# Optimization experiments

Hardware: AMD Instinct MI355X
Metric: run time of the kernel (lower is better)

Reference implementation:

```python
"""Hybrid YOCO-style autoregressive decoder trunk (DEPTH layers, all mixers causal).

Layers 0 .. DEPTH//2-1 (mixer A): gated short convolution y = W_out(B * conv3(C * (W_in x))).
Layers DEPTH//2 .. DEPTH-1 (mixer B): native sparse attention with compressed-block,
selected-block (top-n, gathered) and sliding-window branches, merged by sigmoid gates.
All key/value-side quantities of mixer B (three K/V pairs, compressed block keys/values)
are computed ONCE from the residual stream after the last mixer-A layer and shared by
every mixer-B layer; each B layer owns its query / gate projection and output projection.
Every layer: half-step SwiGLU FFN, token mixer, half-step SwiGLU FFN (macaron); every
sub-layer is wrapped in sandwich RMSNorm and adaLN shift/scale/gate from c.
Positions: ALiBi linear penalties (no rotation) in all attention branches.

Inputs: x (BATCH, SEQ, D_MODEL), c (BATCH, D_MODEL), weights from setup_inputs().
Output: (BATCH, SEQ, D_MODEL).
"""
import jax
import jax.numpy as jnp
from jax import lax

D_MODEL = 1024
BATCH = 8
SEQ = 4096
DEPTH = 4

N_HEADS = 16
HEAD_DIM = D_MODEL // N_HEADS
N_KV_GROUPS = 4
HEADS_PER_GROUP = N_HEADS // N_KV_GROUPS
N_BRANCH = 3
CMP_LEN = 32
CMP_STRIDE = 16
CMP_HIDDEN = 4 * HEAD_DIM
SLC_LEN = 64
SLC_TOP_N = 16
WINDOW = 512
Q_BLOCK = 64
D_FF = 2816
CONV_WIDTH = 3
RMS_EPS = 1e-6
NEG_INF = -1e30
FORCE_SCORE = 1e30


def rms_norm(x, g):
    x32 = x.astype(jnp.float32)
    y = x32 * lax.rsqrt(jnp.mean(x32 * x32, axis=-1, keepdims=True) + RMS_EPS)
    return (y * g.astype(jnp.float32)).astype(x.dtype)


def masked_softmax(s, mask):
    s = jnp.where(mask, s, NEG_INF)
    m = jnp.max(s, axis=-1, keepdims=True)
    e = jnp.where(mask, jnp.exp(s - m), 0.0)
    return e / jnp.maximum(jnp.sum(e, axis=-1, keepdims=True), 1e-30)


def alibi_slopes():
    h = jnp.arange(1, N_HEADS + 1, dtype=jnp.float32)
    return jnp.exp2(-8.0 * h / N_HEADS).reshape(N_KV_GROUPS, HEADS_PER_GROUP)


def modulate_pre(x, g_pre, shift, scale):
    return rms_norm(x, g_pre) * (1.0 + scale[:, None, :]) + shift[:, None, :]


def gated_post_add(x, y, g_post, gate, weight):
    return x + weight * gate[:, None, :] * rms_norm(y, g_post)


def swiglu_ffn(h, w_in, w_out):
    g, u = jnp.split(h @ w_in, 2, axis=-1)
    return (jax.nn.silu(g) * u) @ w_out


def causal_shift(v, n):
    if n == 0:
        return v
    return jnp.pad(v[:, :-n], ((0, 0), (n, 0), (0, 0)))


def short_conv_mixer(h, w_in, conv_w, w_out):
    b_gate, c_gate, u = jnp.split(h @ w_in, 3, axis=-1)
    v = c_gate * u
    y = sum(conv_w[k] * causal_shift(v, CONV_WIDTH - 1 - k) for k in range(CONV_WIDTH))
    return (b_gate * y) @ w_out


def build_shared_kv(x, c, kv_norm_g, kv_ada_w, kv_ada_b, kv_w, cmp_pos, cmp_w1, cmp_w2):
    '''K/V side of every NSA branch, computed once from the residual stream x.'''
    B, S, _ = x.shape
    G, dh = N_KV_GROUPS, HEAD_DIM
    shift, scale = jnp.split(jax.nn.silu(c) @ kv_ada_w + kv_ada_b, 2, axis=-1)
    h = modulate_pre(x, kv_norm_g, shift, scale)
    kv = (h @ kv_w).reshape(B, S, N_BRANCH, 2, G, dh)
    kv = jnp.transpose(kv, (2, 3, 0, 4, 1, 5))
    n_cmp = (S - CMP_LEN) // CMP_STRIDE + 1
    tok = jnp.arange(n_cmp)[:, None] * CMP_STRIDE + jnp.arange(CMP_LEN)[None, :]
    blocks = kv[0][:, :, :, tok] + cmp_pos[:, None, None, None]
    blocks = blocks.reshape(2, B, G, n_cmp, CMP_LEN * dh)
    hid = jax.nn.gelu(jnp.einsum('kbgnf,kfh->kbgnh', blocks, cmp_w1))
    kv_cmp = jnp.einsum('kbgnh,khd->kbgnd', hid, cmp_w2)
    kv_slc = kv[1].reshape(2, B, G, S // SLC_LEN, SLC_LEN, dh)
    kv_win = jnp.pad(kv[2], ((0, 0), (0, 0), (0, 0), (WINDOW, 0), (0, 0)))
    return kv_cmp, kv_slc, kv_win


def nsa_mixer(h, kv_cmp, kv_slc, kv_win, w_in, w_out):
    B, S, _ = h.shape
    G, R, dh = N_KV_GROUPS, HEADS_PER_GROUP, HEAD_DIM
    f32 = jnp.float32
    proj = h @ w_in
    q = proj[..., :N_HEADS * dh].reshape(B, S, G, R, dh) * (dh ** -0.5)
    gates = jax.nn.sigmoid(proj[..., N_HEADS * dh:].astype(f32)).reshape(B, S, N_BRANCH, G, R)
    k_cmp, v_cmp = kv_cmp[0], kv_cmp[1]
    k_slc, v_slc = kv_slc[0], kv_slc[1]
    k_win, v_win = kv_win[0], kv_win[1]
    n_cmp = k_cmp.shape[2]
    n_slc = k_slc.shape[2]
    top_n = min(SLC_TOP_N, n_slc)
    cmp_start = jnp.arange(n_cmp) * CMP_STRIDE
    cmp_end = cmp_start + CMP_LEN - 1
    slc_start = jnp.arange(n_slc) * SLC_LEN
    overlap = ((cmp_start[:, None] < slc_start[None, :] + SLC_LEN)
               & (cmp_end[:, None] >= slc_start[None, :])).astype(f32)
    slopes = alibi_slopes()
    sl5 = slopes[None, :, :, None, None]
    bi = jnp.arange(B)[:, None, None, None]
    gi = jnp.arange(G)[None, :, None, None]
    blk = jnp.arange(n_slc)

    def attend_block(qi):
        q0 = qi * Q_BLOCK
        qb = lax.dynamic_slice_in_dim(q, q0, Q_BLOCK, axis=1)
        t = q0 + jnp.arange(Q_BLOCK)
        d_cmp = t[:, None] - cmp_end[None, :]
        s = jnp.einsum('bqgrd,bgnd->bgrqn', qb, k_cmp, preferred_element_type=f32)
        s = s - sl5 * d_cmp.astype(f32)
        p_cmp = masked_softmax(s, d_cmp >= 0)
        o_cmp = jnp.einsum('bgrqn,bgnd->bqgrd', p_cmp.astype(v_cmp.dtype), v_cmp)
        imp = jnp.einsum('bgrqn,nj->bgqj', p_cmp, overlap)
        cur = t // SLC_LEN
        forced = (blk[None, :] == 0) | (blk[None, :] == cur[:, None]) | (blk[None, :] == cur[:, None] - 1)
        future = slc_start[None, :] > t[:, None]
        imp = jnp.where(forced, FORCE_SCORE, jnp.where(future, NEG_INF, imp))
        _, idx = lax.top_k(imp, top_n)
        k_sel = k_slc[bi, gi, idx]
        v_sel = v_slc[bi, gi, idx]
        d_sel = t[None, None, :, None, None] - (idx[..., None] * SLC_LEN + jnp.arange(SLC_LEN))
        s = jnp.einsum('bqgrd,bgqnld->bgrqnl', qb, k_sel, preferred_element_type=f32)
        s = s - slopes[None, :, :, None, None, None] * d_sel[:, :, None].astype(f32)
        s = s.reshape(B, G, R, Q_BLOCK, top_n * SLC_LEN)
        m_sel = (d_sel >= 0)[:, :, None].reshape(B, G, 1, Q_BLOCK, top_n * SLC_LEN)
        p_sel = masked_softmax(s, m_sel).reshape(B, G, R, Q_BLOCK, top_n, SLC_LEN)
        o_sel = jnp.einsum('bgrqnl,bgqnld->bqgrd', p_sel.astype(v_sel.dtype), v_sel)
        kw = lax.dynamic_slice_in_dim(k_win, q0, WINDOW + Q_BLOCK, axis=2)
        vw = lax.dynamic_slice_in_dim(v_win, q0, WINDOW + Q_BLOCK, axis=2)
        spos = q0 - WINDOW + jnp.arange(WINDOW + Q_BLOCK)
        d_win = t[:, None] - spos[None, :]
        m_win = (d_win >= 0) & (d_win < WINDOW) & (spos[None, :] >= 0)
        s = jnp.einsum('bqgrd,bgkd->bgrqk', qb, kw, preferred_element_type=f32)
        s = s - sl5 * d_win.astype(f32)
        p_win = masked_softmax(s, m_win)
        o_win = jnp.einsum('bgrqk,bgkd->bqgrd', p_win.astype(vw.dtype), vw)
        g = lax.dynamic_slice_in_dim(gates, q0, Q_BLOCK, axis=1)
        o = (g[:, :, 0, :, :, None] * o_cmp.astype(f32)
             + g[:, :, 1, :, :, None] * o_sel.astype(f32)
             + g[:, :, 2, :, :, None] * o_win.astype(f32))
        return o.astype(h.dtype)

    o = lax.map(attend_block, jnp.arange(S // Q_BLOCK))
    o = jnp.moveaxis(o, 0, 1).reshape(B, S, N_HEADS * dh)
    return o @ w_out


def setup_inputs(seed: int = 0) -> dict:
    key = jax.random.key(seed)
    ks = jax.random.split(key, 20)
    f32 = jnp.float32
    D = D_MODEL
    n_a = DEPTH // 2
    n_b = DEPTH - n_a
    kv_cols = N_BRANCH * 2 * N_KV_GROUPS * HEAD_DIM

    def dense(k, shape, fan_in):
        return jax.random.normal(k, shape, f32) * fan_in ** -0.5

    def small(k, shape, s):
        return jax.random.normal(k, shape, f32) * s

    return {
        "x": jax.random.normal(ks[0], (BATCH, SEQ, D), f32),
        "c": jax.random.normal(ks[1], (BATCH, D), f32),
        "ada_w": dense(ks[2], (DEPTH, D, 9 * D), D),
        "ada_b": small(ks[3], (DEPTH, 9 * D), 0.01),
        "norm_g": 1.0 + small(ks[4], (DEPTH, 3, 2, D), 0.05),
        "ffn_w_in": dense(ks[5], (DEPTH, 2, D, 2 * D_FF), D),
        "ffn_w_out": dense(ks[6], (DEPTH, 2, D_FF, D), D_FF),
        "a_w_in": dense(ks[7], (n_a, D, 3 * D), D),
        "a_conv": dense(ks[8], (n_a, CONV_WIDTH, D), CONV_WIDTH),
        "a_w_out": dense(ks[9], (n_a, D, D), D),
        "kv_norm_g": 1.0 + small(ks[10], (D,), 0.05),
        "kv_ada_w": dense(ks[11], (D, 2 * D), D),
        "kv_ada_b": small(ks[12], (2 * D,), 0.01),
        "kv_w": dense(ks[13], (D, kv_cols), D),
        "cmp_pos": small(ks[14], (2, CMP_LEN, HEAD_DIM), 0.1),
        "cmp_w1": dense(ks[15], (2, CMP_LEN * HEAD_DIM, CMP_HIDDEN), CMP_LEN * HEAD_DIM),
        "cmp_w2": dense(ks[16], (2, CMP_HIDDEN, HEAD_DIM), CMP_HIDDEN),
        "b_w_in": dense(ks[17], (n_b, D, N_HEADS * HEAD_DIM + N_BRANCH * N_HEADS), D),
        "b_w_out": dense(ks[18], (n_b, N_HEADS * HEAD_DIM, D), N_HEADS * HEAD_DIM),
    }


def reference(x, c, ada_w, ada_b, norm_g, ffn_w_in, ffn_w_out, a_w_in, a_conv, a_w_out,
              kv_norm_g, kv_ada_w, kv_ada_b, kv_w, cmp_pos, cmp_w1, cmp_w2, b_w_in, b_w_out):
    B = x.shape[0]
    D = x.shape[-1]
    n_a = DEPTH // 2
    kv_cmp = kv_slc = kv_win = None
    for layer in range(DEPTH):
        if layer == n_a:
            kv_cmp, kv_slc, kv_win = build_shared_kv(
                x, c, kv_norm_g, kv_ada_w, kv_ada_b, kv_w, cmp_pos, cmp_w1, cmp_w2)
        mod = (jax.nn.silu(c) @ ada_w[layer] + ada_b[layer]).reshape(B, 3, 3, D)
        g = norm_g[layer]
        h = modulate_pre(x, g[0, 0], mod[:, 0, 0], mod[:, 0, 1])
        y = swiglu_ffn(h, ffn_w_in[layer, 0], ffn_w_out[layer, 0])
        x = gated_post_add(x, y, g[0, 1], mod[:, 0, 2], 0.5)
        h = modulate_pre(x, g[1, 0], mod[:, 1, 0], mod[:, 1, 1])
        if layer < n_a:
            y = short_conv_mixer(h, a_w_in[layer], a_conv[layer], a_w_out[layer])
        else:
            y = nsa_mixer(h, kv_cmp, kv_slc, kv_win, b_w_in[layer - n_a], b_w_out[layer - n_a])
        x = gated_post_add(x, y, g[1, 1], mod[:, 1, 2], 1.0)
        h = modulate_pre(x, g[2, 0], mod[:, 2, 0], mod[:, 2, 1])
        y = swiglu_ffn(h, ffn_w_in[layer, 1], ffn_w_out[layer, 1])
        x = gated_post_add(x, y, g[2, 1], mod[:, 2, 2], 0.5)
    return x
```

## Files before the change

### kernel.hip

```cpp
#include <hip/hip_runtime.h>
#include <hip/hip_cooperative_groups.h>
#include <cstdio>
#include <cstdint>
namespace cg = cooperative_groups;
namespace pg8 {
#define PG8_LAS __attribute__((address_space(3)))
typedef unsigned short bf16_t;
typedef short bf16x8 __attribute__((ext_vector_type(8)));
typedef float f32x4 __attribute__((ext_vector_type(4)));
typedef unsigned u32x4 __attribute__((ext_vector_type(4)));
constexpr int BM = 256, BK = 64, HALF = 128, HTB = HALF * BK * 2  , STAGE_BYTES = 8 * HTB, NXCD = 8, WGM = 8;

__host__ __device__ __forceinline__ int lds_byte(int r, int c) { const int st = (r >> 4) * 2 + (c >> 5), rr = r & 15, cc = c & 31, ob = rr * 64 + cc * 2; return st * 1024 + (ob ^ (((ob >> 9) & 1) << 5)); }
__host__ __device__ __forceinline__ void stage_rc(int b, int& R, int& C) { const int st = b / 1024, sb = b % 1024, swz = sb ^ (((sb >> 9) & 1) << 5); R = (st >> 1) * 16 + swz / 64; C = (st & 1) * 32 + (swz % 64) / 2; }
__host__ __device__ __forceinline__ int perm32(int rho) { const int n = rho >> 4, i = rho & 15; return 8 * (i >> 2) + 4 * n + (i & 3); }

struct Unit { int pm, pn; };
struct Gemm { const bf16_t* A; const bf16_t* Bt; int M, N, K, lda; };

struct StaticOrder {
    int nM, nN, nwg, G, c;
    __host__ __device__ void init(int M, int N, int G_, int c_) { nM = M / BM; nN = N / BM; nwg = nM * nN; G = G_; c = c_; }
    __host__ __device__ bool next(int i, Unit& u) const {
        const long L = (long)i * G + c; if (L >= nwg) return false;
// ... 407 lines not shown
        if (r < 22528) { const int id = r / 2816, q = r % 2816, nb = q >> 4, kb = q & 15, pn = nb >> 3, jb = nb & 7;
            conv_item(PIN(I_FIN) + (size_t)id * 1024 * 5632, 5632, 5632, (jb >> 2) * 2816 + 128 * pn + 32 * (jb & 3), 1024, (bf16_t*)(ws + WS_FIN) + (size_t)id * 5632 * 1024, 32 * nb, kb, scr, X.lane); continue; } r -= 22528;
        if (r < 11264) { const int id = r / 1408, q = r % 1408, nb = q / 44, kb = q % 44;
            conv_item(PIN(I_FOUT) + (size_t)id * 2816 * 1024, 1024, 1024, 32 * nb, 2816, (bf16_t*)(ws + WS_FOUT) + (size_t)id * 1024 * 2816, 32 * nb, kb, scr, X.lane); continue; } r -= 11264;
        if (r < 3072) { const int id = r / 1536, q = r % 1536, nb = q >> 4, kb = q & 15, pn = nb >> 3, jb = nb & 7;
            const int src = pn < 8 ? ((jb >> 2) ? 2048 : 1024) + 128 * pn + 32 * (jb & 3) : 256 * (pn - 8) + 32 * jb;
            conv_item(PIN(I_AIN) + (size_t)id * 1024 * 3072, 3072, 3072, src, 1024, (bf16_t*)(ws + WS_AIN) + (size_t)id * 3072 * 1024, 32 * nb, kb, scr, X.lane); continue; } r -= 3072;
        if (r < 1024) { const int id = r / 512, q = r % 512, nb = q >> 4, kb = q & 15;
            conv_item(PIN(I_AOUT) + (size_t)id * 1024 * 1024, 1024, 1024, 32 * nb, 1024, (bf16_t*)(ws + WS_AOUT) + (size_t)id * 1024 * 1024, 32 * nb, kb, scr, X.lane); continue; } r -= 1024;
        if (r < 768) { const int nb = r >> 4, kb = r & 15;
            conv_item(PIN(I_KVW), 1536, 1536, 32 * nb, 1024, (bf16_t*)(ws + WS_KVW), 32 * nb, kb, scr, X.lane); continue; } r -= 768;
        if (r < 512) { const int id = r / 256, q = r % 256, nb = q >> 5, kb = q & 31;
            conv_item(PIN(I_CW1) + (size_t)id * 2048 * 256, 256, 256, 32 * nb, 2048, (bf16_t*)(ws + WS_CW1) + (size_t)id * 256 * 2048, 32 * nb, kb, scr, X.lane); continue; } r -= 512;
        if (r < 1280) { const int id = r / 640, q = r % 640, nb = q >> 4, kb = q & 15;
            conv_item(PIN(I_BIN) + (size_t)id * 1024 * 1072, 1072, 1072, 32 * nb, 1024, (bf16_t*)(ws + WS_BIN) + (size_t)id * 1280 * 1024, 32 * nb, kb, scr, X.lane); continue; } r -= 1280;
        { const int id = r / 512, q = r % 512, nb = q >> 4, kb = q & 15;
            conv_item(PIN(I_BOUT) + (size_t)id * 1024 * 1024, 1024, 1024, 32 * nb, 1024, (bf16_t*)(ws + WS_BOUT) + (size_t)id * 1024 * 1024, 32 * nb, kb, scr, X.lane); }
    }
}

struct UpdArgs { const float* xin; float* xout; const bf16_t* y; const float* part; const float* gate; const float* gpost; float w; int bstride;
                 const float* gpre; const float* shift; const float* scale; bf16_t* h; const float* gpre2; const float* shift2; const float* scale2; bf16_t* h2; };
__device__ __forceinline__ void update_phase(const Ctx& X, const UpdArgs& A) {
    const int gw = X.bid * 8 + X.wave, NGW = X.G * 8, c0 = 4 * X.lane;
    for (int row = gw; row < T; row += NGW) {
        const int b = row >> 12;
        f32x4 xv[4];
#pragma unroll
        for (int j = 0; j < 4; ++j) xv[j] = *(const f32x4*)(A.xin + (size_t)row * D + c0 + 256 * j);
        if (A.y) {
            const f32x4* pp = (const f32x4*)(A.part + (size_t)row * 16); const f32x4 p0 = pp[0], p1 = pp[1], p2 = pp[2], p3 = pp[3];
            const float ssq = ((p0[0] + p0[1]) + (p0[2] + p0[3])) + ((p1[0] + p1[1]) + (p1[2] + p1[3])) + ((p2[0] + p2[1]) + (p2[2] + p2[3])) + ((p3[0] + p3[1]) + (p3[2] + p3[3]));
            const float rs = A.w * __builtin_amdgcn_rsqf(ssq * (1.f / D) + EPS);
#pragma unroll
            for (int j = 0; j < 4; ++j) { const int c = c0 + 256 * j; const u32x2 yy = *(const u32x2*)(A.y + (size_t)row * D + c);
                const f32x4 gt = *(const f32x4*)(A.gate + (size_t)b * A.bstride + c), gp = *(const f32x4*)(A.gpost + c);
                const f32x4 yv = {__uint_as_float(yy.x << 16), __uint_as_float(yy.x & 0xffff0000u), __uint_as_float(yy.y << 16), __uint_as_float(yy.y & 0xffff0000u)};
                xv[j] = xv[j] + gt * gp * yv * rs; }
        }
        if (A.xout) {
#pragma unroll
            for (int j = 0; j < 4; ++j) *(f32x4*)(A.xout + (size_t)row * D + c0 + 256 * j) = xv[j];
        }
        if (A.h) {
            float s = 0.f;
#pragma unroll
            for (int j = 0; j < 4; ++j) s += (xv[j][0] * xv[j][0] + xv[j][1] * xv[j][1]) + (xv[j][2] * xv[j][2] + xv[j][3] * xv[j][3]);
            const float r = __builtin_amdgcn_rsqf(wave_sum(s) * (1.f / D) + EPS);
#pragma unroll
            for (int j = 0; j < 4; ++j) { const int c = c0 + 256 * j;
                const f32x4 g = *(const f32x4*)(A.gpre + c), sh = *(const f32x4*)(A.shift + (size_t)b * A.bstride + c), scl = *(const f32x4*)(A.scale + (size_t)b * A.bstride + c);
                const f32x4 hv = xv[j] * r * g * (scl + 1.f) + sh; u32x2 o; o.x = cvt_pk_bf16(hv[0], hv[1]); o.y = cvt_pk_bf16(hv[2], hv[3]);
                *(u32x2*)(A.h + (size_t)row * D + c) = o; }
            if (A.h2) {
#pragma unroll
                for (int j = 0; j < 4; ++j) { const int c = c0 + 256 * j;
                    const f32x4 g = *(const f32x4*)(A.gpre2 + c), sh = *(const f32x4*)(A.shift2 + (size_t)b * 2048 + c), scl = *(const f32x4*)(A.scale2 + (size_t)b * 2048 + c);
                    const f32x4 hv = xv[j] * r * g * (scl + 1.f) + sh; u32x2 o; o.x = cvt_pk_bf16(hv[0], hv[1]); o.y = cvt_pk_bf16(hv[2], hv[3]);
                    *(u32x2*)(A.h2 + (size_t)row * D + c) = o; }
            }
        }
    }
}

__device__ __forceinline__ void unpack8(const u32x4 w, float (&f)[8]) {
    f[0] = __uint_as_float(w.x << 16); f[1] = __uint_as_float(w.x & 0xffff0000u); f[2] = __uint_as_float(w.y << 16); f[3] = __uint_as_float(w.y & 0xffff0000u);
    f[4] = __uint_as_float(w.z << 16); f[5] = __uint_as_float(w.z & 0xffff0000u); f[6] = __uint_as_float(w.w << 16); f[7] = __uint_as_float(w.w & 0xffff0000u);
}
__device__ __forceinline__ void conv_phase(const Ctx& X, const bf16_t* V, const bf16_t* Bg, const float* cw, bf16_t* Z) {
    const int gt = X.bid * 512 + X.tid, NT = X.G * 512;
    for (int i = gt; i < T * 128; i += NT) {
        const int row = i >> 7, c = (i & 127) * 8, s = row & 4095;
        const u32x4 z0 = {0u, 0u, 0u, 0u};
        const u32x4 v2 = *(const u32x4*)(V + (size_t)row * D + c), v1 = s >= 1 ? *(const u32x4*)(V + (size_t)(row - 1) * D + c) : z0, v0 = s >= 2 ? *(const u32x4*)(V + (size_t)(row - 2) * D + c) : z0;
        const u32x4 bb = *(const u32x4*)(Bg + (size_t)row * D + c);
        float a0[8], a1[8], a2[8], bf[8], o[8]; unpack8(v0, a0); unpack8(v1, a1); unpack8(v2, a2); unpack8(bb, bf);
#pragma unroll
        for (int e = 0; e < 8; ++e) o[e] = bf[e] * (cw[c + e] * a0[e] + cw[D + c + e] * a1[e] + cw[2 * D + c + e] * a2[e]);
        u32x4 w; w.x = cvt_pk_bf16(o[0], o[1]); w.y = cvt_pk_bf16(o[2], o[3]); w.z = cvt_pk_bf16(o[4], o[5]); w.w = cvt_pk_bf16(o[6], o[7]);
        *(u32x4*)(Z + (size_t)row * D + c) = w;
    }
}

__device__ __forceinline__ void cmp2_phase(const Ctx& X, const bf16_t* hidc, const float* w2, bf16_t* kcmp, bf16_t* vcmpT) {
// ... 54 lines not shown
    if (!full) {
#pragma unroll
        for (int v = 0; v < 16; ++v) s[v] = ((vm >> v) & 1u) ? s[v] : -1e30f;
    }
    float tm = max16(s);
    tm = fmaxf(tm, __shfl_xor(tm, 32)) + off;
    const float mn = fmaxf(m, tm);
    if (__any(mn > m)) { const float al = fexp2(m - mn); l *= al; o[0] = o[0] * al; o[1] = o[1] * al; }
    m = mn; const float ml = mn - off;
    float ps = 0.f;
    if (full) {
#pragma unroll
        for (int v = 0; v < 16; ++v) { const float p = fexp2(s[v] - ml); s[v] = p; ps += p; }
    } else {
#pragma unroll
        for (int v = 0; v < 16; ++v) { const float p = ((vm >> v) & 1u) ? fexp2(s[v] - ml) : 0.f; s[v] = p; ps += p; }
    }
    l += ps;
}

__device__ __forceinline__ void glds16(const void* gsrc, unsigned lds_dst) { unsigned keep;
    asm volatile("s_mov_b32 %0, m0\n\ts_mov_b32 m0, %2\n\ts_nop 0\n\tglobal_load_lds_dwordx4 %1, off\n\ts_mov_b32 m0, %0" : "=&s"(keep) : "v"(gsrc), "s"(lds_dst) : "memory"); }
struct AttnSrc { const bf16_t *Kc, *Vc, *Kw, *Vw, *Ks, *Vs; };
__device__ __forceinline__ void ring_load(const AttnSrc& S, int type, int key0, unsigned slot_addr, int wave, int j, int h, int jr) {
    const bf16_t* src;
    if (wave < 4) { const bf16_t* kb = type == 0 ? S.Kc : (type == 1 ? S.Kw : S.Ks); src = kb + (size_t)(key0 + jr) * 64 + 16 * wave + 8 * h; }
    else { const int idx = wave - 4, s = idx >> 1, dt = idx & 1; const bf16_t* vb = type == 0 ? S.Vc : (type == 1 ? S.Vw : S.Vs); const int ldv = type == 0 ? 256 : 4096;
           src = vb + (size_t)(dt * 32 + j) * ldv + key0 + 16 * s + 8 * h; }
    glds16(src, slot_addr + (unsigned)wave * 1024u);
}
#define RING_WAIT_BAR() do { asm volatile("s_waitcnt vmcnt(6)" ::: "memory"); __builtin_amdgcn_s_barrier(); asm volatile("" ::: "memory"); } while (0)
#define RING_DRAIN_BAR() do { asm volatile("s_waitcnt vmcnt(0) lgkmcnt(0)" ::: "memory"); __builtin_amdgcn_s_barrier(); asm volatile("" ::: "memory"); } while (0)
__device__ __forceinline__ void ring_read_k(bf16x8 (&kf)[4], const LAS unsigned char* slot, int lane) {
#pragma unroll
    for (int ks = 0; ks < 4; ++ks) kf[ks] = *(const LAS bf16x8*)(slot + ks * 1024 + lane * 16);
}
__device__ __forceinline__ void ring_read_v(bf16x8 (&vf)[4], const LAS unsigned char* slot, int lane) {
#pragma unroll
    for (int i = 0; i < 4; ++i) vf[i] = *(const LAS bf16x8*)(slot + 4096 + i * 1024 + lane * 16);
}

__device__ __forceinline__ void attn_item(const Ctx& X, const AttnArgs& A, int b, int g, int qt, const int mode = 3) {
    int lane_ = X.lane; asm volatile("" : "+v"(lane_));
    const int lane = lane_, h = lane >> 5, j = lane & 31, ql = j >> 2, r = j & 3, wave = X.wave;
    const int tb = qt * 64, t0 = tb + wave * 8, t = t0 + ql, head = g * 4 + r, bg = b * 4 + g, cur = qt;
    const size_t row = (size_t)b * SEQ + t;
    RING_DRAIN_BAR();
    bf16x8 qf[4];
#pragma unroll
    for (int ks = 0; ks < 4; ++ks) qf[ks] = *(const bf16x8*)(A.Q + row * D + head * 64 + ks * 16 + h * 8);
    const float sl2 = fexp2(-0.5f * (float)(head + 1)) * LOG2E;
    const int jr = (j & ~12) | ((j & 4) << 1) | ((j & 8) >> 1);
    const float g0 = A.gates[row * 48 + head], g1 = A.gates[row * 48 + 16 + head], g2 = A.gates[row * 48 + 32 + head];
    f32x16 o[2], bc;
#pragma unroll
    for (int v = 0; v < 16; ++v) { o[0][v] = 0.f; o[1][v] = 0.f; }
    LAS float* cm = (LAS float*)(X.lds + wave * 8192);
    LAS float* ob = cm + lane;
    const LAS unsigned char* ring = X.lds + 65536;
    const unsigned ring_a = (unsigned)(unsigned long long)ring;
    LAS unsigned long long* ux = (LAS unsigned long long*)(X.lds + 131072);
    AttnSrc S; S.Kc = A.kcmp + (size_t)bg * 256 * 64; S.Vc = A.vcmpT + (size_t)bg * 64 * 256; S.Kw = A.KW + (size_t)bg * 4096 * 64; S.Vw = A.VWt + (size_t)bg * 64 * 4096;
    S.Ks = A.KS + (size_t)bg * 4096 * 64; S.Vs = A.VSt + (size_t)bg * 64 * 4096;
    float m, l;
    bf16x8 kc[4], vf[4];

    const int ntb = (((tb + 63 - 31) >> 4) >> 5) + 1;
    const int nmax_w = (t0 + 7 - 31) >> 4, nmax_t = (t - 31) >> 4, nmin_w = (t0 - 31) >> 4;
    const int ntile = nmax_w >= 0 ? (nmax_w >> 5) + 1 : 0;
#pragma unroll
    for (int v = 0; v < 16; ++v) bc[v] = 16.f * sl2 * (float)(8 * h + 16 * (v >> 3) + (v & 7)) + sl2 * (float)(31 - ql);
    m = -1e30f; l = 0.f;
    {
        const int n1 = 2 * ntb;
#define CMP_TILE(i) ((i) < ntb ? ntb - 1 - (i) : 2 * ntb - 1 - min((i), n1 - 1))
        for (int i = 0; i < 7; ++i) ring_load(S, 0, CMP_TILE(i) * 32, ring_a + (unsigned)(i & 7) * 8192u, wave, j, h, jr);
        float inv = 0.f;
#pragma unroll 1
        for (int i = 0; i < n1; ++i) {
            RING_WAIT_BAR();
            ring_load(S, 0, CMP_TILE(i + 7) * 32, ring_a + (unsigned)((i + 7) & 7) * 8192u, wave, j, h, jr);
            const int tile = CMP_TILE(i); const LAS unsigned char* slot = ring + (i & 7) * 8192;
            if (i == ntb) { l += __shfl_xor(l, 32); inv = 1.f / fmaxf(l, 1e-30f); }
            if (tile < ntile) {
                ring_read_k(kc, slot, lane);
                const unsigned vm = run_mask(tile * 32 + 8 * h, 0, nmax_t) | (run_mask(tile * 32 + 16 + 8 * h, 0, nmax_t) << 8);
                const float off = sl2 * (float)(512 * tile - t0);
                if (i < ntb) {
                    f32x16 s = qk_mma(kc, qf, bc);
                    softmax_step(s, tile * 32 + 31 <= nmin_w, vm, off, m, l, o);
                } else {
                    ring_read_v(vf, slot, lane);
                    f32x16 s = qk_mma(kc, qf, bc);
                    const float ml = m - off;
#pragma unroll
                    for (int v = 0; v < 16; ++v) {
                        const float p = ((vm >> v) & 1u) ? fexp2(s[v] - ml) * inv : 0.f; s[v] = p;
                        float x = p; x += __shfl_xor(x, 1); x += __shfl_xor(x, 2);
                        if ((v & 3) == r) cm[ql * 256 + tile * 32 + 16 * (v >> 3) + 8 * h + (v & 7)] = x;
                    }
                    pv_mma(o, vf, s);
                }
            }
        }
#undef CMP_TILE
    }
    RING_DRAIN_BAR();
    const int kt1b = (tb + 63) >> 5, kt0b = max(tb - 511, 0) >> 5, nW = kt1b - kt0b + 1;
    const int kt0 = max(t0 - 511, 0) >> 5, kt1 = (t0 + 7) >> 5;
    int li = 0;
    for (; li < 7 && li < nW; ++li) ring_load(S, 1, (kt1b - li) * 32, ring_a + (unsigned)(li & 7) * 8192u, wave, j, h, jr);
    unsigned long long mq = 0ull, uni = 0ull, alln = ~0ull;
    {
        const unsigned long long causal = cur >= 63 ? ~0ull : ((1ull << (cur + 1)) - 1ull);
        if (cur + 1 <= 16) { mq = causal; uni = causal; alln = causal; }
        else {
#pragma unroll 1
            for (int q = 0; q < 8; ++q) {
                float iv;
                if (lane == 0 || lane == cur || lane == cur - 1) iv = 1e30f;
                else if (lane > cur) iv = -1.f;
                else { const LAS float* c = cm + q * 256 + 4 * lane; iv = (((c[-1] + c[0]) + c[1]) + c[2]) + c[3]; }
                const int ib = __float_as_int(iv);
                int Tb = 0; unsigned long long ge = causal;
#pragma unroll 1
                for (int bit = 30; bit >= 0; --bit) {
                    const int cand = Tb | (1 << bit); const unsigned long long bm = __ballot(ib >= cand); const int c = __popcll(bm);
                    if (c >= 16) { Tb = cand; ge = bm; if (c == 16) break; }
                }
                unsigned long long mk = ge;
                if (__popcll(ge) > 16) {
                    const unsigned long long gt = __ballot(ib > Tb); unsigned long long eq = ge & ~gt; int need = 16 - __popcll(gt); mk = gt;
                    for (; need > 0; --need) { const unsigned long long low = eq & (0ull - eq); mk |= low; eq ^= low; }
                }
                mk &= causal;
                uni |= mk; alln &= mk; if (ql == q) mq = mk;
            }
        }
    }
    if (lane == 0) ux[wave] = uni;
    asm volatile("s_waitcnt lgkmcnt(0)" ::: "memory"); __builtin_amdgcn_s_barrier(); asm volatile("" ::: "memory");
    unsigned long long bun = 0ull;
#pragma unroll
    for (int w = 0; w < 8; ++w) bun |= ux[w];
    { const unsigned lo = __builtin_amdgcn_readfirstlane((unsigned)bun), hi = __builtin_amdgcn_readfirstlane((unsigned)(bun >> 32)); bun = ((unsigned long long)hi << 32) | lo; }
    const int n2 = nW + 2 * __popcll(bun);
    unsigned long long lmask = bun; int ljb = 0;
#define LOAD_STEP2() do { int ty_, k0_; \
        if (li < nW) { ty_ = 1; k0_ = (kt1b - li) * 32; } \
        else { ty_ = 2; if (li < n2) { if (((li - nW) & 1) == 0) { ljb = 63 - __builtin_clzll(lmask); lmask &= ~(1ull << ljb); k0_ = ljb * 64 + 32; } else k0_ = ljb * 64; } else k0_ = ljb * 64; } \
        ring_load(S, ty_, k0_, ring_a + (unsigned)(li & 7) * 8192u, wave, j, h, jr); ++li; } while (0)
    while (li < 7) LOAD_STEP2();
#pragma unroll
    for (int v = 0; v < 16; ++v) { ob[v * 64] = g0 * o[0][v]; ob[(16 + v) * 64] = g0 * o[1][v]; o[0][v] = 0.f; o[1][v] = 0.f; }
#pragma unroll
    for (int v = 0; v < 16; ++v) bc[v] = sl2 * (float)(8 * h + 16 * (v >> 3) + (v & 7) - ql);
    m = -1e30f; l = 0.f;
    int ci = 0;
#pragma unroll 1
    for (; ci < nW; ++ci) {
        RING_WAIT_BAR();
        LOAD_STEP2();
        const int kt = kt1b - ci, key0 = kt * 32; const LAS unsigned char* slot = ring + (ci & 7) * 8192;
        if (kt >= kt0 && kt <= kt1 && (mode & 2)) {
            ring_read_k(kc, slot, lane); ring_read_v(vf, slot, lane);
            f32x16 s = qk_mma(kc, qf, bc);
            const bool full = (key0 + 31 <= t0) && (key0 >= t0 + 7 - 511);
            const unsigned vm = run_mask(key0 + 8 * h, t - 511, t) | (run_mask(key0 + 16 + 8 * h, t - 511, t) << 8);
            softmax_step(s, full, vm, sl2 * (float)(key0 - t0), m, l, o);
            pv_mma(o, vf, s);
        }
    }
    {
        l += __shfl_xor(l, 32);
        const float sc = g2 / fmaxf(l, 1e-30f);
#pragma unroll
        for (int v = 0; v < 16; ++v) { ob[v * 64] += sc * o[0][v]; ob[(16 + v) * 64] += sc * o[1][v]; o[0][v] = 0.f; o[1][v] = 0.f; }
    }
    m = -1e30f; l = 0.f;
    {
        unsigned long long cmask = bun; int jb = 0;
#pragma unroll 1
        for (; ci < n2; ++ci) {
            RING_WAIT_BAR();
            LOAD_STEP2();
            int hf;
            if (((ci - nW) & 1) == 0) { jb = 63 - __builtin_clzll(cmask); cmask &= ~(1ull << jb); hf = 1; } else hf = 0;
            const int key0 = jb * 64 + hf * 32; const LAS unsigned char* slot = ring + (ci & 7) * 8192;
            if (((uni >> jb) & 1ull) && (mode & 1)) {
                ring_read_k(kc, slot, lane); ring_read_v(vf, slot, lane);
                f32x16 s = qk_mma(kc, qf, bc);
                const bool mine = (mq >> jb) & 1ull;
                const bool full = ((alln >> jb) & 1ull) && (key0 + 31 <= t0);
                const unsigned vm = mine ? (run_mask(key0 + 8 * h, 0, t) | (run_mask(key0 + 16 + 8 * h, 0, t) << 8)) : 0u;
                softmax_step(s, full, vm, sl2 * (float)(key0 - t0), m, l, o);
                pv_mma(o, vf, s);
            }
        }
    }
#undef LOAD_STEP2
    {
        l += __shfl_xor(l, 32);
        const float sc = g1 / fmaxf(l, 1e-30f);
#pragma unroll
        for (int v = 0; v < 16; ++v) { o[0][v] = ob[v * 64] + sc * o[0][v]; o[1][v] = ob[(16 + v) * 64] + sc * o[1][v]; }
    }
    bf16_t* op = A.O + row * D + head * 64 + 4 * h;
#pragma unroll
    for (int dt = 0; dt < 2; ++dt)
#pragma unroll
        for (int v4 = 0; v4 < 4; ++v4) { u32x2 w; w.x = cvt_pk_bf16(o[dt][4 * v4], o[dt][4 * v4 + 1]); w.y = cvt_pk_bf16(o[dt][4 * v4 + 2], o[dt][4 * v4 + 3]); *(u32x2*)(op + 32 * dt + 8 * v4) = w; }
}
__device__ __forceinline__ void attn_phase(const Ctx& X, const AttnArgs& A, const int mode = 3) {
    for (int i = 0;; ++i) {
        const int k = i * X.G + ((i & 1) ? X.G - 1 - X.bid : X.bid);
        if (i * X.G >= 2048) break;
        if (k < 2048) { const int qt = 63 - (k >> 5), bg = k & 31; attn_item(X, A, bg >> 2, bg & 3, qt, mode); }
    }
    RING_DRAIN_BAR();
// ... 57 lines not shown
            __builtin_amdgcn_fence(__ATOMIC_ACQUIRE, "agent");
            xb_add(&bar[XB_XGEN(b.x)], 1u);
            asm volatile("s_waitcnt vmcnt(0)" ::: "memory");
        } else {
            XB_SPIN(xb_ld(&bar[XB_XGEN(b.x)]) == gen, bar);
            __builtin_amdgcn_fence(__ATOMIC_ACQUIRE, "agent");
            asm volatile("s_waitcnt vmcnt(0)" ::: "memory");
        }
    }
    __syncthreads();
}

__global__ void __launch_bounds__(512, 2) yoco_fwd(Params Pk) {
    extern __shared__ __attribute__((aligned(16))) unsigned char lds_raw[];
    cg::grid_group grid = cg::this_grid();
    { LAS Params* LP = (LAS Params*)((LAS unsigned char*)lds_raw); if (threadIdx.x == 0) {
#pragma unroll
        for (int i = 0; i < 19; ++i) LP->in[i] = Pk.in[i];
        LP->out = Pk.out; LP->ws = Pk.ws; LP->ph_lo = Pk.ph_lo; LP->ph_hi = Pk.ph_hi; } }
    volatile LAS unsigned* xb_st = (volatile LAS unsigned*)((LAS unsigned char*)lds_raw + 192);
    if (threadIdx.x == 0) { xb_st[0] = 0u; xb_st[1] = 0u; }
    unsigned* const xb_words = (unsigned*)(Pk.ws + WS_BAR);
    if (blockIdx.x == 0) { for (int i = threadIdx.x; i < XCD_BAR_WORDS; i += 512) __hip_atomic_store(xb_words + i, 0u, __ATOMIC_RELAXED, __HIP_MEMORY_SCOPE_AGENT); }
    __syncthreads();
    const int ph_lo = Pk.ph_lo, ph_hi = Pk.ph_hi;
    if (ph_lo == 0) {
        int tid_ = threadIdx.x, g_ = gridDim.x, b_ = blockIdx.x; asm volatile("" : "+v"(tid_), "+s"(g_), "+s"(b_));
        Ctx X; X.lds = (LAS unsigned char*)lds_raw + 256; X.tid = tid_; X.lane = X.tid & 63; X.wave = __builtin_amdgcn_readfirstlane(X.tid >> 6); X.G = g_; X.bid = b_;
#ifndef REP_P0
#define REP_P0 1
#endif
        for (int rep_ = 0; rep_ < REP_P0; ++rep_) { p0_phase(X, (const LAS Params*)(X.lds - 256)); __syncthreads(); }
        grid.sync();
    }
    (void)xcd_barrier_post(xb_words, xb_st);
    int dupflag_ = 0; (void)dupflag_;
    for (int ph = ph_lo < 1 ? 1 : ph_lo; ph < ph_hi; ++ph) {
        int cur_st_ = -1; (void)cur_st_;
        asm volatile("" ::: "memory");
        int tid_ = threadIdx.x, g_ = gridDim.x, b_ = blockIdx.x; asm volatile("" : "+v"(tid_), "+s"(g_), "+s"(b_));
        Ctx X; X.lds = (LAS unsigned char*)lds_raw + 256; X.tid = tid_; X.lane = X.tid & 63; X.wave = __builtin_amdgcn_readfirstlane(X.tid >> 6); X.G = g_; X.bid = b_;
        Params P;
        { const LAS Params* LP = (const LAS Params*)(X.lds - 256);
          P.in[I_X] = uptr(LP->in[I_X]); P.in[I_NORMG] = uptr(LP->in[I_NORMG]); P.in[I_ACONV] = uptr(LP->in[I_ACONV]); P.in[I_KVNG] = uptr(LP->in[I_KVNG]); P.in[I_CW2] = uptr(LP->in[I_CW2]);
          P.out = uptr(LP->out); P.ws = uptr(LP->ws); }
        unsigned char* ws = P.ws;
        bf16_t* const H = (bf16_t*)(ws + WS_H); bf16_t* const HID = (bf16_t*)(ws + WS_HID); bf16_t* const HID2 = (bf16_t*)(ws + WS_HID + 64 * MiB); bf16_t* const Y = (bf16_t*)(ws + WS_Y);
        float* const PART = (float*)(ws + WS_PART); float* const GATES = (float*)(ws + WS_GATES);
        const float* const MOD = (const float*)(ws + WS_MOD); const float* const KVMOD = (const float*)(ws + WS_KVMOD);
        const float* const NG = P.in[I_NORMG];
        if (ph == 1) {
            UpdArgs U{}; U.xin = P.in[I_X]; U.xout = P.out; U.bstride = 9216; U.gpre = NG; U.shift = MOD; U.scale = MOD + 1024; U.h = H;

#ifndef SKIP_UPD
update_phase(X, U);
#endif

        } else {
// ... 124 lines not shown
```

Before: 8.164 ms.

## Widen attention K/V ring to 64-key swizzled slots, batch update rows, reorder startup sync

The attention ring buffer now holds 64-key blocks in four 16 KB slots instead of 32-key tiles in eight 8 KB slots. Loads use an XOR swizzle with two 16-byte loads per lane, and each slot is processed as two 32-key halves. This halves the ring iterations and barriers per branch and is meant to cut LDS bank conflicts. The residual update phase now issues loads for two rows before computing, to raise memory-level parallelism. Startup does a grid sync, then always runs p0, then uses an XCD barrier instead of a conditional grid sync; the ph_lo==0 guard is dropped, which changes behaviour when starting mid-phase.

Result: faster. 8.001 ms (-2.0%).

```diff
diff --git a/kernel.hip b/kernel.hip
--- a/kernel.hip
+++ b/kernel.hip
@@ -453,44 +453,54 @@
 struct UpdArgs { const float* xin; float* xout; const bf16_t* y; const float* part; const float* gate; const float* gpost; float w; int bstride;
                  const float* gpre; const float* shift; const float* scale; bf16_t* h; const float* gpre2; const float* shift2; const float* scale2; bf16_t* h2; };
 __device__ __forceinline__ void update_phase(const Ctx& X, const UpdArgs& A) {
+    constexpr int R = 2;
     const int gw = X.bid * 8 + X.wave, NGW = X.G * 8, c0 = 4 * X.lane;
-    for (int row = gw; row < T; row += NGW) {
-        const int b = row >> 12;
-        f32x4 xv[4];
-#pragma unroll
-        for (int j = 0; j < 4; ++j) xv[j] = *(const f32x4*)(A.xin + (size_t)row * D + c0 + 256 * j);
-        if (A.y) {
-            const f32x4* pp = (const f32x4*)(A.part + (size_t)row * 16); const f32x4 p0 = pp[0], p1 = pp[1], p2 = pp[2], p3 = pp[3];
-            const float ssq = ((p0[0] + p0[1]) + (p0[2] + p0[3])) + ((p1[0] + p1[1]) + (p1[2] + p1[3])) + ((p2[0] + p2[1]) + (p2[2] + p2[3])) + ((p3[0] + p3[1]) + (p3[2] + p3[3]));
-            const float rs = A.w * __builtin_amdgcn_rsqf(ssq * (1.f / D) + EPS);
-#pragma unroll
-            for (int j = 0; j < 4; ++j) { const int c = c0 + 256 * j; const u32x2 yy = *(const u32x2*)(A.y + (size_t)row * D + c);
-                const f32x4 gt = *(const f32x4*)(A.gate + (size_t)b * A.bstride + c), gp = *(const f32x4*)(A.gpost + c);
-                const f32x4 yv = {__uint_as_float(yy.x << 16), __uint_as_float(yy.x & 0xffff0000u), __uint_as_float(yy.y << 16), __uint_as_float(yy.y & 0xffff0000u)};
-                xv[j] = xv[j] + gt * gp * yv * rs; }
-        }
-        if (A.xout) {
-#pragma unroll
-            for (int j = 0; j < 4; ++j) *(f32x4*)(A.xout + (size_t)row * D + c0 + 256 * j) = xv[j];
-        }
-        if (A.h) {
-            float s = 0.f;
-#pragma unroll
-            for (int j = 0; j < 4; ++j) s += (xv[j][0] * xv[j][0] + xv[j][1] * xv[j][1]) + (xv[j][2] * xv[j][2] + xv[j][3] * xv[j][3]);
-            const float r = __builtin_amdgcn_rsqf(wave_sum(s) * (1.f / D) + EPS);
-#pragma unroll
-            for (int j = 0; j < 4; ++j) { const int c = c0 + 256 * j;
-                const f32x4 g = *(const f32x4*)(A.gpre + c), sh = *(const f32x4*)(A.shift + (size_t)b * A.bstride + c), scl = *(const f32x4*)(A.scale + (size_t)b * A.bstride + c);
-                const f32x4 hv = xv[j] * r * g * (scl + 1.f) + sh; u32x2 o; o.x = cvt_pk_bf16(hv[0], hv[1]); o.y = cvt_pk_bf16(hv[2], hv[3]);
-                *(u32x2*)(A.h + (size_t)row * D + c) = o; }
-            if (A.h2) {
+    for (int row0 = gw; row0 < T; row0 += R * NGW) {
+        f32x4 xv[R][4]; u32x2 yy[R][4]; f32x4 pp[R][4];
+#pragma unroll
+        for (int q = 0; q < R; ++q) { const int row = min(row0 + q * NGW, T - 1);
+#pragma unroll
+            for (int j = 0; j < 4; ++j) xv[q][j] = *(const f32x4*)(A.xin + (size_t)row * D + c0 + 256 * j);
+            if (A.y) {
+#pragma unroll
+                for (int j = 0; j < 4; ++j) { yy[q][j] = *(const u32x2*)(A.y + (size_t)row * D + c0 + 256 * j); pp[q][j] = *(const f32x4*)(A.part + (size_t)row * 16 + 4 * j); }
+            }
+        }
+#pragma unroll
+        for (int q = 0; q < R; ++q) { const int row = row0 + q * NGW; if (row < T) {
+            const int b = row >> 12;
+            if (A.y) {
+                const float ssq = ((pp[q][0][0] + pp[q][0][1]) + (pp[q][0][2] + pp[q][0][3])) + ((pp[q][1][0] + pp[q][1][1]) + (pp[q][1][2] + pp[q][1][3])) + ((pp[q][2][0] + pp[q][2][1]) + (pp[q][2][2] + pp[q][2][3])) + ((pp[q][3][0] + pp[q][3][1]) + (pp[q][3][2] + pp[q][3][3]));
+                const float rs = A.w * __builtin_amdgcn_rsqf(ssq * (1.f / D) + EPS);
 #pragma unroll
                 for (int j = 0; j < 4; ++j) { const int c = c0 + 256 * j;
-                    const f32x4 g = *(const f32x4*)(A.gpre2 + c), sh = *(const f32x4*)(A.shift2 + (size_t)b * 2048 + c), scl = *(const f32x4*)(A.scale2 + (size_t)b * 2048 + c);
-                    const f32x4 hv = xv[j] * r * g * (scl + 1.f) + sh; u32x2 o; o.x = cvt_pk_bf16(hv[0], hv[1]); o.y = cvt_pk_bf16(hv[2], hv[3]);
-                    *(u32x2*)(A.h2 + (size_t)row * D + c) = o; }
-            }
-        }
+                    const f32x4 gt = *(const f32x4*)(A.gate + (size_t)b * A.bstride + c), gp = *(const f32x4*)(A.gpost + c);
+                    const f32x4 yv = {__uint_as_float(yy[q][j].x << 16), __uint_as_float(yy[q][j].x & 0xffff0000u), __uint_as_float(yy[q][j].y << 16), __uint_as_float(yy[q][j].y & 0xffff0000u)};
+                    xv[q][j] = xv[q][j] + gt * gp * yv * rs; }
+            }
+            if (A.xout) {
+#pragma unroll
+                for (int j = 0; j < 4; ++j) *(f32x4*)(A.xout + (size_t)row * D + c0 + 256 * j) = xv[q][j];
+            }
+            if (A.h) {
+                float s = 0.f;
+#pragma unroll
+                for (int j = 0; j < 4; ++j) s += (xv[q][j][0] * xv[q][j][0] + xv[q][j][1] * xv[q][j][1]) + (xv[q][j][2] * xv[q][j][2] + xv[q][j][3] * xv[q][j][3]);
+                const float r = __builtin_amdgcn_rsqf(wave_sum(s) * (1.f / D) + EPS);
+#pragma unroll
+                for (int j = 0; j < 4; ++j) { const int c = c0 + 256 * j;
+                    const f32x4 g = *(const f32x4*)(A.gpre + c), sh = *(const f32x4*)(A.shift + (size_t)b * A.bstride + c), scl = *(const f32x4*)(A.scale + (size_t)b * A.bstride + c);
+                    const f32x4 hv = xv[q][j] * r * g * (scl + 1.f) + sh; u32x2 o; o.x = cvt_pk_bf16(hv[0], hv[1]); o.y = cvt_pk_bf16(hv[2], hv[3]);
+                    *(u32x2*)(A.h + (size_t)row * D + c) = o; }
+                if (A.h2) {
+#pragma unroll
+                    for (int j = 0; j < 4; ++j) { const int c = c0 + 256 * j;
+                        const f32x4 g = *(const f32x4*)(A.gpre2 + c), sh = *(const f32x4*)(A.shift2 + (size_t)b * 2048 + c), scl = *(const f32x4*)(A.scale2 + (size_t)b * 2048 + c);
+                        const f32x4 hv = xv[q][j] * r * g * (scl + 1.f) + sh; u32x2 o; o.x = cvt_pk_bf16(hv[0], hv[1]); o.y = cvt_pk_bf16(hv[2], hv[3]);
+                        *(u32x2*)(A.h2 + (size_t)row * D + c) = o; }
+                }
+            }
+        } }
     }
 }
 
@@ -591,22 +601,29 @@
 __device__ __forceinline__ void glds16(const void* gsrc, unsigned lds_dst) { unsigned keep;
     asm volatile("s_mov_b32 %0, m0\n\ts_mov_b32 m0, %2\n\ts_nop 0\n\tglobal_load_lds_dwordx4 %1, off\n\ts_mov_b32 m0, %0" : "=&s"(keep) : "v"(gsrc), "s"(lds_dst) : "memory"); }
 struct AttnSrc { const bf16_t *Kc, *Vc, *Kw, *Vw, *Ks, *Vs; };
-__device__ __forceinline__ void ring_load(const AttnSrc& S, int type, int key0, unsigned slot_addr, int wave, int j, int h, int jr) {
-    const bf16_t* src;
-    if (wave < 4) { const bf16_t* kb = type == 0 ? S.Kc : (type == 1 ? S.Kw : S.Ks); src = kb + (size_t)(key0 + jr) * 64 + 16 * wave + 8 * h; }
-    else { const int idx = wave - 4, s = idx >> 1, dt = idx & 1; const bf16_t* vb = type == 0 ? S.Vc : (type == 1 ? S.Vw : S.Vs); const int ldv = type == 0 ? 256 : 4096;
-           src = vb + (size_t)(dt * 32 + j) * ldv + key0 + 16 * s + 8 * h; }
-    glds16(src, slot_addr + (unsigned)wave * 1024u);
-}
-#define RING_WAIT_BAR() do { asm volatile("s_waitcnt vmcnt(6)" ::: "memory"); __builtin_amdgcn_s_barrier(); asm volatile("" ::: "memory"); } while (0)
+__device__ __forceinline__ void ring_load(const AttnSrc& S, int type, int key0, unsigned slot_addr, int wave, int lane) {
+    const int q = lane & 7;
+#pragma unroll
+    for (int e = 0; e < 2; ++e) {
+        const int pr = (2 * wave + e) & 7, i = 8 * pr + (lane >> 3), c = q ^ ((i >> 1) & 7);
+        const bf16_t* src;
+        if (wave < 4) { const bf16_t* kb = type == 0 ? S.Kc : (type == 1 ? S.Kw : S.Ks); const int il = i & 31, kp = (il & ~12) | ((il & 4) << 1) | ((il & 8) >> 1);
+                        src = kb + (size_t)(key0 + (i & 32) + kp) * 64 + 8 * c; }
+        else { const bf16_t* vb = type == 0 ? S.Vc : (type == 1 ? S.Vw : S.Vs); const int ldv = type == 0 ? 256 : 4096; src = vb + (size_t)i * ldv + key0 + 8 * c; }
+        glds16(src, slot_addr + (wave < 4 ? 0u : 8192u) + (unsigned)pr * 1024u);
+    }
+}
+#define RING_WAIT_BAR() do { asm volatile("s_waitcnt vmcnt(4)" ::: "memory"); __builtin_amdgcn_s_barrier(); asm volatile("" ::: "memory"); } while (0)
 #define RING_DRAIN_BAR() do { asm volatile("s_waitcnt vmcnt(0) lgkmcnt(0)" ::: "memory"); __builtin_amdgcn_s_barrier(); asm volatile("" ::: "memory"); } while (0)
-__device__ __forceinline__ void ring_read_k(bf16x8 (&kf)[4], const LAS unsigned char* slot, int lane) {
-#pragma unroll
-    for (int ks = 0; ks < 4; ++ks) kf[ks] = *(const LAS bf16x8*)(slot + ks * 1024 + lane * 16);
-}
-__device__ __forceinline__ void ring_read_v(bf16x8 (&vf)[4], const LAS unsigned char* slot, int lane) {
-#pragma unroll
-    for (int i = 0; i < 4; ++i) vf[i] = *(const LAS bf16x8*)(slot + 4096 + i * 1024 + lane * 16);
+__device__ __forceinline__ void ring_read_k(bf16x8 (&kf)[4], const LAS unsigned char* slot, int hf, int rowoff, int sw, int h) {
+#pragma unroll
+    for (int ks = 0; ks < 4; ++ks) kf[ks] = *(const LAS bf16x8*)(slot + hf * 4096 + rowoff + (((2 * ks + h) * 16) ^ sw));
+}
+__device__ __forceinline__ void ring_read_v(bf16x8 (&vf)[4], const LAS unsigned char* slot, int hf, int rowoff, int sw, int h) {
+#pragma unroll
+    for (int s = 0; s < 2; ++s)
+#pragma unroll
+        for (int dt = 0; dt < 2; ++dt) vf[s * 2 + dt] = *(const LAS bf16x8*)(slot + 8192 + dt * 4096 + rowoff + (((4 * hf + 2 * s + h) * 16) ^ sw));
 }
 
 __device__ __forceinline__ void attn_item(const Ctx& X, const AttnArgs& A, int b, int g, int qt, const int mode = 3) {
@@ -614,12 +631,12 @@
     const int lane = lane_, h = lane >> 5, j = lane & 31, ql = j >> 2, r = j & 3, wave = X.wave;
     const int tb = qt * 64, t0 = tb + wave * 8, t = t0 + ql, head = g * 4 + r, bg = b * 4 + g, cur = qt;
     const size_t row = (size_t)b * SEQ + t;
+    const int rowoff = j * 128, sw = ((j >> 1) & 7) * 16;
     RING_DRAIN_BAR();
     bf16x8 qf[4];
 #pragma unroll
     for (int ks = 0; ks < 4; ++ks) qf[ks] = *(const bf16x8*)(A.Q + row * D + head * 64 + ks * 16 + h * 8);
     const float sl2 = fexp2(-0.5f * (float)(head + 1)) * LOG2E;
-    const int jr = (j & ~12) | ((j & 4) << 1) | ((j & 8) >> 1);
     const float g0 = A.gates[row * 48 + head], g1 = A.gates[row * 48 + 16 + head], g2 = A.gates[row * 48 + 32 + head];
     f32x16 o[2], bc;
 #pragma unroll
@@ -634,51 +651,55 @@
     float m, l;
     bf16x8 kc[4], vf[4];
 
-    const int ntb = (((tb + 63 - 31) >> 4) >> 5) + 1;
+    const int ntb = (((tb + 63 - 31) >> 4) >> 5) + 1, nb1 = (ntb + 1) >> 1;
     const int nmax_w = (t0 + 7 - 31) >> 4, nmax_t = (t - 31) >> 4, nmin_w = (t0 - 31) >> 4;
     const int ntile = nmax_w >= 0 ? (nmax_w >> 5) + 1 : 0;
 #pragma unroll
     for (int v = 0; v < 16; ++v) bc[v] = 16.f * sl2 * (float)(8 * h + 16 * (v >> 3) + (v & 7)) + sl2 * (float)(31 - ql);
     m = -1e30f; l = 0.f;
     {
-        const int n1 = 2 * ntb;
-#define CMP_TILE(i) ((i) < ntb ? ntb - 1 - (i) : 2 * ntb - 1 - min((i), n1 - 1))
-        for (int i = 0; i < 7; ++i) ring_load(S, 0, CMP_TILE(i) * 32, ring_a + (unsigned)(i & 7) * 8192u, wave, j, h, jr);
+        const int n1 = 2 * nb1;
+#define CMP_BLK(i) ((i) < nb1 ? nb1 - 1 - (i) : 2 * nb1 - 1 - min((i), n1 - 1))
+        for (int i = 0; i < 3; ++i) ring_load(S, 0, CMP_BLK(i) * 64, ring_a + (unsigned)(i & 3) * 16384u, wave, lane);
         float inv = 0.f;
 #pragma unroll 1
         for (int i = 0; i < n1; ++i) {
             RING_WAIT_BAR();
-            ring_load(S, 0, CMP_TILE(i + 7) * 32, ring_a + (unsigned)((i + 7) & 7) * 8192u, wave, j, h, jr);
-            const int tile = CMP_TILE(i); const LAS unsigned char* slot = ring + (i & 7) * 8192;
-            if (i == ntb) { l += __shfl_xor(l, 32); inv = 1.f / fmaxf(l, 1e-30f); }
-            if (tile < ntile) {
-                ring_read_k(kc, slot, lane);
-                const unsigned vm = run_mask(tile * 32 + 8 * h, 0, nmax_t) | (run_mask(tile * 32 + 16 + 8 * h, 0, nmax_t) << 8);
-                const float off = sl2 * (float)(512 * tile - t0);
-                if (i < ntb) {
-                    f32x16 s = qk_mma(kc, qf, bc);
-                    softmax_step(s, tile * 32 + 31 <= nmin_w, vm, off, m, l, o);
-                } else {
-                    ring_read_v(vf, slot, lane);
-                    f32x16 s = qk_mma(kc, qf, bc);
-                    const float ml = m - off;
-#pragma unroll
-                    for (int v = 0; v < 16; ++v) {
-                        const float p = ((vm >> v) & 1u) ? fexp2(s[v] - ml) * inv : 0.f; s[v] = p;
-                        float x = p; x += __shfl_xor(x, 1); x += __shfl_xor(x, 2);
-                        if ((v & 3) == r) cm[ql * 256 + tile * 32 + 16 * (v >> 3) + 8 * h + (v & 7)] = x;
+            ring_load(S, 0, CMP_BLK(i + 3) * 64, ring_a + (unsigned)((i + 3) & 3) * 16384u, wave, lane);
+            const int blk = CMP_BLK(i); const LAS unsigned char* slot = ring + (i & 3) * 16384;
+            if (i == nb1) { l += __shfl_xor(l, 32); inv = 1.f / fmaxf(l, 1e-30f); }
+#pragma unroll 1
+            for (int hf = 1; hf >= 0; --hf) {
+                const int tile = 2 * blk + hf;
+                if (tile < ntile) {
+                    ring_read_k(kc, slot, hf, rowoff, sw, h);
+                    const unsigned vm = run_mask(tile * 32 + 8 * h, 0, nmax_t) | (run_mask(tile * 32 + 16 + 8 * h, 0, nmax_t) << 8);
+                    const float off = sl2 * (float)(512 * tile - t0);
+                    if (i < nb1) {
+                        f32x16 s = qk_mma(kc, qf, bc);
+                        softmax_step(s, tile * 32 + 31 <= nmin_w, vm, off, m, l, o);
+                    } else {
+                        ring_read_v(vf, slot, hf, rowoff, sw, h);
+                        f32x16 s = qk_mma(kc, qf, bc);
+                        const float ml = m - off;
+#pragma unroll
+                        for (int v = 0; v < 16; ++v) {
+                            const float p = ((vm >> v) & 1u) ? fexp2(s[v] - ml) * inv : 0.f; s[v] = p;
+                            float x = p; x += __shfl_xor(x, 1); x += __shfl_xor(x, 2);
+                            if ((v & 3) == r) cm[ql * 256 + tile * 32 + 16 * (v >> 3) + 8 * h + (v & 7)] = x;
+                        }
+                        pv_mma(o, vf, s);
                     }
-                    pv_mma(o, vf, s);
                 }
             }
         }
-#undef CMP_TILE
+#undef CMP_BLK
     }
     RING_DRAIN_BAR();
-    const int kt1b = (tb + 63) >> 5, kt0b = max(tb - 511, 0) >> 5, nW = kt1b - kt0b + 1;
+    const int wb1b = qt, wb0b = max(tb - 511, 0) >> 6, nWb = wb1b - wb0b + 1;
     const int kt0 = max(t0 - 511, 0) >> 5, kt1 = (t0 + 7) >> 5;
     int li = 0;
-    for (; li < 7 && li < nW; ++li) ring_load(S, 1, (kt1b - li) * 32, ring_a + (unsigned)(li & 7) * 8192u, wave, j, h, jr);
+    for (; li < 3 && li < nWb; ++li) ring_load(S, 1, (wb1b - li) * 64, ring_a + (unsigned)(li & 3) * 16384u, wave, lane);
     unsigned long long mq = 0ull, uni = 0ull, alln = ~0ull;
     {
         const unsigned long long causal = cur >= 63 ? ~0ull : ((1ull << (cur + 1)) - 1ull);
@@ -713,13 +734,13 @@
 #pragma unroll
     for (int w = 0; w < 8; ++w) bun |= ux[w];
     { const unsigned lo = __builtin_amdgcn_readfirstlane((unsigned)bun), hi = __builtin_amdgcn_readfirstlane((unsigned)(bun >> 32)); bun = ((unsigned long long)hi << 32) | lo; }
-    const int n2 = nW + 2 * __popcll(bun);
+    const int n2 = nWb + __popcll(bun);
     unsigned long long lmask = bun; int ljb = 0;
 #define LOAD_STEP2() do { int ty_, k0_; \
-        if (li < nW) { ty_ = 1; k0_ = (kt1b - li) * 32; } \
-        else { ty_ = 2; if (li < n2) { if (((li - nW) & 1) == 0) { ljb = 63 - __builtin_clzll(lmask); lmask &= ~(1ull << ljb); k0_ = ljb * 64 + 32; } else k0_ = ljb * 64; } else k0_ = ljb * 64; } \
-        ring_load(S, ty_, k0_, ring_a + (unsigned)(li & 7) * 8192u, wave, j, h, jr); ++li; } while (0)
-    while (li < 7) LOAD_STEP2();
+        if (li < nWb) { ty_ = 1; k0_ = (wb1b - li) * 64; } \
+        else { ty_ = 2; if (li < n2) { ljb = 63 - __builtin_clzll(lmask); lmask &= ~(1ull << ljb); } k0_ = ljb * 64; } \
+        ring_load(S, ty_, k0_, ring_a + (unsigned)(li & 3) * 16384u, wave, lane); ++li; } while (0)
+    while (li < 3) LOAD_STEP2();
 #pragma unroll
     for (int v = 0; v < 16; ++v) { ob[v * 64] = g0 * o[0][v]; ob[(16 + v) * 64] = g0 * o[1][v]; o[0][v] = 0.f; o[1][v] = 0.f; }
 #pragma unroll
@@ -727,17 +748,21 @@
     m = -1e30f; l = 0.f;
     int ci = 0;
 #pragma unroll 1
-    for (; ci < nW; ++ci) {
+    for (; ci < nWb; ++ci) {
         RING_WAIT_BAR();
         LOAD_STEP2();
-        const int kt = kt1b - ci, key0 = kt * 32; const LAS unsigned char* slot = ring + (ci & 7) * 8192;
-        if (kt >= kt0 && kt <= kt1 && (mode & 2)) {
-            ring_read_k(kc, slot, lane); ring_read_v(vf, slot, lane);
-            f32x16 s = qk_mma(kc, qf, bc);
-            const bool full = (key0 + 31 <= t0) && (key0 >= t0 + 7 - 511);
-            const unsigned vm = run_mask(key0 + 8 * h, t - 511, t) | (run_mask(key0 + 16 + 8 * h, t - 511, t) << 8);
-            softmax_step(s, full, vm, sl2 * (float)(key0 - t0), m, l, o);
-            pv_mma(o, vf, s);
+        const int wb = wb1b - ci; const LAS unsigned char* slot = ring + (ci & 3) * 16384;
+#pragma unroll 1
+        for (int hf = 1; hf >= 0; --hf) {
+            const int kt = 2 * wb + hf, key0 = kt * 32;
+            if (kt >= kt0 && kt <= kt1 && (mode & 2)) {
+                ring_read_k(kc, slot, hf, rowoff, sw, h); ring_read_v(vf, slot, hf, rowoff, sw, h);
+                f32x16 s = qk_mma(kc, qf, bc);
+                const bool full = (key0 + 31 <= t0) && (key0 >= t0 + 7 - 511);
+                const unsigned vm = run_mask(key0 + 8 * h, t - 511, t) | (run_mask(key0 + 16 + 8 * h, t - 511, t) << 8);
+                softmax_step(s, full, vm, sl2 * (float)(key0 - t0), m, l, o);
+                pv_mma(o, vf, s);
+            }
         }
     }
     {
@@ -748,22 +773,27 @@
     }
     m = -1e30f; l = 0.f;
     {
-        unsigned long long cmask = bun; int jb = 0;
+        unsigned long long cmask = bun;
 #pragma unroll 1
         for (; ci < n2; ++ci) {
             RING_WAIT_BAR();
             LOAD_STEP2();
-            int hf;
-            if (((ci - nW) & 1) == 0) { jb = 63 - __builtin_clzll(cmask); cmask &= ~(1ull << jb); hf = 1; } else hf = 0;
-            const int key0 = jb * 64 + hf * 32; const LAS unsigned char* slot = ring + (ci & 7) * 8192;
+            const int jb = 63 - __builtin_clzll(cmask); cmask &= ~(1ull << jb);
+            const LAS unsigned char* slot = ring + (ci & 3) * 16384;
             if (((uni >> jb) & 1ull) && (mode & 1)) {
-                ring_read_k(kc, slot, lane); ring_read_v(vf, slot, lane);
-                f32x16 s = qk_mma(kc, qf, bc);
                 const bool mine = (mq >> jb) & 1ull;
-                const bool full = ((alln >> jb) & 1ull) && (key0 + 31 <= t0);
-                const unsigned vm = mine ? (run_mask(key0 + 8 * h, 0, t) | (run_mask(key0 + 16 + 8 * h, 0, t) << 8)) : 0u;
-                softmax_step(s, full, vm, sl2 * (float)(key0 - t0), m, l, o);
-                pv_mma(o, vf, s);
+#pragma unroll 1
+                for (int hf = 1; hf >= 0; --hf) {
+                    const int key0 = jb * 64 + hf * 32;
+                    if (key0 <= t0 + 7) {
+                        ring_read_k(kc, slot, hf, rowoff, sw, h); ring_read_v(vf, slot, hf, rowoff, sw, h);
+                        f32x16 s = qk_mma(kc, qf, bc);
+                        const bool full = ((alln >> jb) & 1ull) && (key0 + 31 <= t0);
+                        const unsigned vm = mine ? (run_mask(key0 + 8 * h, 0, t) | (run_mask(key0 + 16 + 8 * h, 0, t) << 8)) : 0u;
+                        softmax_step(s, full, vm, sl2 * (float)(key0 - t0), m, l, o);
+                        pv_mma(o, vf, s);
+                    }
+                }
             }
         }
     }
@@ -867,18 +897,17 @@
     if (threadIdx.x == 0) { xb_st[0] = 0u; xb_st[1] = 0u; }
     unsigned* const xb_words = (unsigned*)(Pk.ws + WS_BAR);
     if (blockIdx.x == 0) { for (int i = threadIdx.x; i < XCD_BAR_WORDS; i += 512) __hip_atomic_store(xb_words + i, 0u, __ATOMIC_RELAXED, __HIP_MEMORY_SCOPE_AGENT); }
+    asm volatile("s_waitcnt vmcnt(0)" ::: "memory");
     __syncthreads();
     const int ph_lo = Pk.ph_lo, ph_hi = Pk.ph_hi;
-    if (ph_lo == 0) {
+    grid.sync();
+    (void)xcd_barrier_post(xb_words, xb_st);
+    {
         int tid_ = threadIdx.x, g_ = gridDim.x, b_ = blockIdx.x; asm volatile("" : "+v"(tid_), "+s"(g_), "+s"(b_));
         Ctx X; X.lds = (LAS unsigned char*)lds_raw + 256; X.tid = tid_; X.lane = X.tid & 63; X.wave = __builtin_amdgcn_readfirstlane(X.tid >> 6); X.G = g_; X.bid = b_;
-#ifndef REP_P0
-#define REP_P0 1
-#endif
-        for (int rep_ = 0; rep_ < REP_P0; ++rep_) { p0_phase(X, (const LAS Params*)(X.lds - 256)); __syncthreads(); }
-        grid.sync();
-    }
-    (void)xcd_barrier_post(xb_words, xb_st);
+        p0_phase(X, (const LAS Params*)(X.lds - 256)); __syncthreads();
+        XcdBarrier xbar; xbar.bar = xb_words; xbar.x = xb_xcc_id(); xbar.st = xb_st; xcd_barrier(xbar);
+    }
     int dupflag_ = 0; (void)dupflag_;
     for (int ph = ph_lo < 1 ? 1 : ph_lo; ph < ph_hi; ++ph) {
         int cur_st_ = -1; (void)cur_st_;
```
